# Kernel tuning notes

Measured on AMD Instinct MI355X. Metric: run time of the kernel, lower is better.

## Reference

```python
import jax, jax.numpy as jnp
from jax import lax
import numpy as np


D_MODEL = 1024
BATCH = 4
SEQ = 4096
DEPTH = 4

D_MIX = D_MODEL
D_CONV = D_MIX // 4
D_CONF = D_MIX // 4
D_DN = D_MIX // 2
DN_HEADS = 4
DN_HEAD_DIM = D_DN // DN_HEADS
SHORT_CONV_W = 3
CONF_CONV_W = 31
DN_CONV_W = 4
DN_CHUNK = 64
D_FF = ((8 * D_MODEL + 3 * 256 - 1) // (3 * 256)) * 256
IN_COLS = 3 * D_CONV + 2 * D_CONF + 4 * D_DN + 2 * DN_HEADS
N_MOD = 6
EPS = 1e-6


def rmsnorm(x, g):
    xf = x.astype(jnp.float32)
    y = xf * lax.rsqrt(jnp.mean(xf * xf, axis=-1, keepdims=True) + EPS)
    return y.astype(x.dtype) * g


def layernorm(x, g, b):
    xf = x.astype(jnp.float32)
    mu = jnp.mean(xf, axis=-1, keepdims=True)
    var = jnp.mean(jnp.square(xf - mu), axis=-1, keepdims=True)
    return ((xf - mu) * lax.rsqrt(var + 1e-5)).astype(x.dtype) * g + b


def causal_dwconv(x, w):
    K, C = w.shape
    xp = jnp.pad(x, ((0, 0), (K - 1, 0), (0, 0)))
    return lax.conv_general_dilated(xp, w[:, None, :].astype(x.dtype), window_strides=(1,), padding='VALID',
                                    dimension_numbers=('NWC', 'WIO', 'NWC'), feature_group_count=C)


def l2norm(x):
    return x * lax.rsqrt(jnp.sum(x * x, axis=-1, keepdims=True) + EPS)


def chunk_gated_delta_rule(q, k, v, g, beta):
    Bsz, T, H, Dk = q.shape
    C = DN_CHUNK
    N = T // C
    def to_chunks(t):
        return t.reshape(Bsz, N, C, H, -1).transpose(0, 3, 1, 2, 4)
    q = to_chunks(q) * (Dk ** -0.5)
    k = to_chunks(k)
    v = to_chunks(v)
    beta = beta.reshape(Bsz, N, C, H).transpose(0, 3, 1, 2)
    g = jnp.cumsum(g.reshape(Bsz, N, C, H).transpose(0, 3, 1, 2), axis=-1)
    causal = jnp.tril(jnp.ones((C, C), dtype=bool))
    strict = jnp.tril(jnp.ones((C, C), dtype=bool), -1)
    diff = g[..., :, None] - g[..., None, :]
    decay = jnp.where(causal, jnp.exp(jnp.where(causal, diff, 0.0)), 0.0)
    k_beta = k * beta[..., None]
    v_beta = v * beta[..., None]
    Lm = jnp.where(strict, jnp.einsum('bhncd,bhnsd->bhncs', k_beta, k) * decay, 0.0)
    eye = jnp.eye(C, dtype=q.dtype)
    Tm = lax.linalg.triangular_solve(eye + Lm, jnp.broadcast_to(eye, Lm.shape), left_side=True,
                                     lower=True, unit_diagonal=True)
    u = jnp.einsum('bhncs,bhnse->bhnce', Tm, v_beta)
    w = jnp.einsum('bhncs,bhnsd->bhncd', Tm, k_beta * jnp.exp(g)[..., None])
    qk = jnp.where(causal, jnp.einsum('bhncd,bhnsd->bhncs', q, k) * decay, 0.0)

    def step(S, inp):
        q_i, k_i, u_i, w_i, g_i, qk_i = inp
        v_new = u_i - jnp.einsum('bhcd,bhde->bhce', w_i, S)
        o = (jnp.einsum('bhcd,bhde->bhce', q_i * jnp.exp(g_i)[..., None], S)
             + jnp.einsum('bhcs,bhse->bhce', qk_i, v_new))
        g_last = g_i[..., -1]
        S = (S * jnp.exp(g_last)[..., None, None]
             + jnp.einsum('bhcd,bhce->bhde', k_i * jnp.exp(g_last[..., None] - g_i)[..., None], v_new))
        return S, o

    xs = tuple(jnp.moveaxis(t, 2, 0) for t in (q, k, u, w, g, qk))
    S0 = jnp.zeros((Bsz, H, Dk, v.shape[-1]), jnp.float32)
    _, o = lax.scan(step, S0, xs)
    return o.transpose(1, 0, 3, 2, 4).reshape(Bsz, T, H, -1)


def setup_inputs(seed: int = 0) -> dict:
    key = jax.random.key(seed)
    ks = jax.random.split(key, 24)
    f32 = jnp.float32
    def nrm(k, shape, scale):
        return jax.random.normal(k, shape, f32) * scale
    L, D = DEPTH, D_MODEL
    dt = jax.random.uniform(ks[13], (L, DN_HEADS), f32, minval=1e-3, maxval=0.1)
    return {
        'x': nrm(ks[0], (BATCH, SEQ, D), 1.0),
        'c': nrm(ks[1], (BATCH, D), 1.0),
        'w_ada': nrm(ks[2], (L, D, N_MOD * D), 0.5 * D ** -0.5),
        'b_ada': nrm(ks[3], (L, N_MOD * D), 0.02),
        'norm_mix_g': 1.0 + nrm(ks[4], (L, D), 0.02),
        'norm_ffn_g': 1.0 + nrm(ks[5], (L, D), 0.02),
        'w_in': nrm(ks[6], (L, D, IN_COLS), D ** -0.5),
        'conv_a_w': nrm(ks[7], (L, SHORT_CONV_W, D_CONV), SHORT_CONV_W ** -0.5),
        'conf_dw_w': nrm(ks[8], (L, CONF_CONV_W, D_CONF), CONF_CONV_W ** -0.5),
        'conf_dw_b': nrm(ks[9], (L, D_CONF), 0.02),
        'conf_ln_g': 1.0 + nrm(ks[10], (L, D_CONF), 0.02),
        'conf_ln_b': nrm(ks[11], (L, D_CONF), 0.02),
        'dn_conv_w': nrm(ks[12], (L, DN_CONV_W, 3 * D_DN), DN_CONV_W ** -0.5),
        'dn_a_log': jnp.log(jax.random.uniform(ks[14], (L, DN_HEADS), f32, minval=1.0, maxval=16.0)),
        'dn_dt_bias': dt + jnp.log(-jnp.expm1(-dt)),
        'dn_norm_g': 1.0 + nrm(ks[15], (L, DN_HEAD_DIM), 0.02),
        'w_out': nrm(ks[16], (L, D_MIX, D), D_MIX ** -0.5),
        'w_ffn_in': nrm(ks[17], (L, D, 2 * D_FF), D ** -0.5),
        'w_ffn_out': nrm(ks[18], (L, D_FF, D), D_FF ** -0.5),
        'final_norm_g': 1.0 + nrm(ks[19], (D,), 0.02),
    }


def reference(x, c, w_ada, b_ada, norm_mix_g, norm_ffn_g, w_in, conv_a_w, conf_dw_w, conf_dw_b,
              conf_ln_g, conf_ln_b, dn_conv_w, dn_a_log, dn_dt_bias, dn_norm_g, w_out,
              w_ffn_in, w_ffn_out, final_norm_g):
    Bsz, T, _ = x.shape
    c_act = jax.nn.silu(c)
    sizes = [D_CONV] * 3 + [D_CONF] * 2 + [D_DN] * 4 + [DN_HEADS] * 2
    split_idx = np.cumsum(sizes)[:-1].tolist()
    for l in range(DEPTH):
        mod = (c_act @ w_ada[l] + b_ada[l])[:, None, :]
        sh1, sc1, g1, sh2, sc2, g2 = jnp.split(mod, N_MOD, axis=-1)

        h = rmsnorm(x, norm_mix_g[l]) * (1.0 + sc1) + sh1
        proj = h @ w_in[l]
        (a_b, a_c, a_v, b_a, b_g, c_q, c_k, c_v, c_z, c_alpha, c_beta) = jnp.split(proj, split_idx, axis=-1)

        y_a = a_b * causal_dwconv(a_c * a_v, conv_a_w[l])

        u = b_a * jax.nn.sigmoid(b_g)
        u = causal_dwconv(u, conf_dw_w[l]) + conf_dw_b[l]
        y_b = jax.nn.silu(layernorm(u, conf_ln_g[l], conf_ln_b[l]))

        qkv = jax.nn.silu(causal_dwconv(jnp.concatenate([c_q, c_k, c_v], axis=-1), dn_conv_w[l]))
        q, k, v = jnp.split(qkv.astype(jnp.float32), 3, axis=-1)
        q = l2norm(q.reshape(Bsz, T, DN_HEADS, DN_HEAD_DIM))
        k = l2norm(k.reshape(Bsz, T, DN_HEADS, DN_HEAD_DIM))
        v = v.reshape(Bsz, T, DN_HEADS, DN_HEAD_DIM)
        gdec = -jnp.exp(dn_a_log[l].astype(jnp.float32)) * jax.nn.softplus(
            c_alpha.astype(jnp.float32) + dn_dt_bias[l].astype(jnp.float32))
        beta = jax.nn.sigmoid(c_beta.astype(jnp.float32))
        o = chunk_gated_delta_rule(q, k, v, gdec, beta).astype(x.dtype)
        z = c_z.reshape(Bsz, T, DN_HEADS, DN_HEAD_DIM)
        y_c = (rmsnorm(o, dn_norm_g[l]) * jax.nn.silu(z)).reshape(Bsz, T, D_DN)

        mix = jnp.concatenate([y_a, y_b, y_c], axis=-1) @ w_out[l]
        x = x + g1 * mix

        h = rmsnorm(x, norm_ffn_g[l]) * (1.0 + sc2) + sh2
        gate, up = jnp.split(h @ w_ffn_in[l], 2, axis=-1)
        x = x + g2 * ((jax.nn.silu(gate) * up) @ w_ffn_out[l])
    return rmsnorm(x, final_norm_g)
```

## Files before the change

### kernel.hip

```cpp
#include <hip/hip_runtime.h>
#include <hip/hip_cooperative_groups.h>
#include <cstdio>
namespace cg = cooperative_groups;

#ifndef ONE_LAUNCH
#define ONE_LAUNCH 1
#endif
#ifndef REPEAT_MASK
#define REPEAT_MASK 0
#endif

#define LAS __attribute__((address_space(3)))
typedef unsigned short bf16_t;
typedef short bf16x8 __attribute__((ext_vector_type(8)));
typedef float f32x4 __attribute__((ext_vector_type(4)));
typedef float f32x2 __attribute__((ext_vector_type(2)));
typedef unsigned u32x4 __attribute__((ext_vector_type(4)));
typedef unsigned u32x2 __attribute__((ext_vector_type(2)));
typedef __bf16 nbf16x2 __attribute__((ext_vector_type(2)));

constexpr int MTOK = 16384, DM = 1024, NL = 4, NB = 4, SEQ = 4096;
constexpr int NIN = 3336, NINP = 3584, DFF = 2816, NF1 = 2 * DFF, NMOD = 6 * DM;
constexpr int LDS_BYTES = 131072 + 64 + 6144 + 17408, LDS_BAR_OFF = 131072, LDS_CW_OFF = 131072 + 64, LDS_TF_OFF = LDS_CW_OFF + 6144;
constexpr int NPH = 1 + 9 * NL + 1;
// ... 258 lines not shown
                const int pn = nd0 >> 8, half = (nd0 >> 7) & 1, sub = nd0 & 127; ns0 = half * DFF + pn * 128 + sub;
                dst = (bf16_t*)(p.ws + WS_WF1) + (size_t)l * NF1 * DM; }
            else { r -= 2560; const int kt = r / 16, nt = r % 16; src = p.w_ffn_out + (size_t)l * DFF * DM; Ns = DM; Nvalid = DM; Kd = DFF; k0 = kt * 64; nd0 = nt * 64; ns0 = nd0;
                dst = (bf16_t*)(p.ws + WS_WF2) + (size_t)l * DM * DFF; }
            LAS float* tile = (LAS float*)L + tt * (64 * 65);
            const int kk = tid >> 4, c4 = (tid & 15) * 4;
            f32x4 v0 = {0.f, 0.f, 0.f, 0.f}, v1 = {0.f, 0.f, 0.f, 0.f};
            if (ns0 + c4 < Nvalid) { v0 = *(const f32x4*)(src + (size_t)(k0 + kk) * Ns + ns0 + c4); v1 = *(const f32x4*)(src + (size_t)(k0 + kk + 32) * Ns + ns0 + c4); }
            tile[kk * 65 + c4 + 0] = v0[0]; tile[kk * 65 + c4 + 1] = v0[1]; tile[kk * 65 + c4 + 2] = v0[2]; tile[kk * 65 + c4 + 3] = v0[3];
            tile[(kk + 32) * 65 + c4 + 0] = v1[0]; tile[(kk + 32) * 65 + c4 + 1] = v1[1]; tile[(kk + 32) * 65 + c4 + 2] = v1[2]; tile[(kk + 32) * 65 + c4 + 3] = v1[3];
            dstp[tt] = dst + (size_t)nd0 * Kd + k0; kd[tt] = Kd;
        }
        __syncthreads();
#pragma unroll
        for (int tt = 0; tt < 4; ++tt) {
            LAS float* tile = (LAS float*)L + tt * (64 * 65);
            const int nn = tid >> 3, k8 = (tid & 7) * 8; float f[8];
#pragma unroll
            for (int i = 0; i < 8; ++i) f[i] = tile[(k8 + i) * 65 + nn];
            *(u32x4*)(dstp[tt] + (size_t)nn * kd[tt] + k8) = pack8(f);
        }
    }
}

__device__ __forceinline__ void phase_norm(const int tidx, const float* xin, const float* g, const float* modl, int shoff, int scoff, bf16_t* hout) {
    const int wave = tidx >> 6, lane = tidx & 63;
    for (int row0 = (blockIdx.x * 8 + wave) * 2; row0 < MTOK; row0 += gridDim.x * 16) {
        const int b = row0 >> 12;
        f32x4 v[2][4], gg[4], sc[4], sh[4];
#pragma unroll
        for (int rr = 0; rr < 2; ++rr)
#pragma unroll
            for (int i = 0; i < 4; ++i) v[rr][i] = *(const f32x4*)(xin + (size_t)(row0 + rr) * DM + i * 256 + lane * 4);
#pragma unroll
        for (int i = 0; i < 4; ++i) { const int k = i * 256 + lane * 4;
            gg[i] = *(const f32x4*)(g + k); sc[i] = *(const f32x4*)(modl + (size_t)b * NMOD + scoff + k); sh[i] = *(const f32x4*)(modl + (size_t)b * NMOD + shoff + k); }
#pragma unroll
        for (int rr = 0; rr < 2; ++rr) {
            float ss = 0.f;
#pragma unroll
            for (int i = 0; i < 4; ++i) ss += v[rr][i][0] * v[rr][i][0] + v[rr][i][1] * v[rr][i][1] + v[rr][i][2] * v[rr][i][2] + v[rr][i][3] * v[rr][i][3];
            ss = wave_sum(ss);
            const float rinv = rsqrtf(ss * (1.f / DM) + 1e-6f);
#pragma unroll
            for (int i = 0; i < 4; ++i) { const int k = i * 256 + lane * 4;
                const f32x4 y = v[rr][i] * rinv * gg[i] * (sc[i] + 1.f) + sh[i];
                u32x2 w; w.x = pk2(y[0], y[1]); w.y = pk2(y[2], y[3]);
                *(u32x2*)(hout + (size_t)(row0 + rr) * DM + k) = w; }
        }
    }
}
__device__ __forceinline__ void phase_final(const int tidx, float* x, const float* g) {
    const int wave = tidx >> 6, lane = tidx & 63;
    for (int row0 = (blockIdx.x * 8 + wave) * 2; row0 < MTOK; row0 += gridDim.x * 16) {
        f32x4 v[2][4], gg[4];
#pragma unroll
        for (int rr = 0; rr < 2; ++rr)
#pragma unroll
            for (int i = 0; i < 4; ++i) v[rr][i] = *(const f32x4*)(x + (size_t)(row0 + rr) * DM + i * 256 + lane * 4);
#pragma unroll
        for (int i = 0; i < 4; ++i) gg[i] = *(const f32x4*)(g + i * 256 + lane * 4);
#pragma unroll
        for (int rr = 0; rr < 2; ++rr) {
            float ss = 0.f;
#pragma unroll
            for (int i = 0; i < 4; ++i) ss += v[rr][i][0] * v[rr][i][0] + v[rr][i][1] * v[rr][i][1] + v[rr][i][2] * v[rr][i][2] + v[rr][i][3] * v[rr][i][3];
            ss = wave_sum(ss);
            const float rinv = rsqrtf(ss * (1.f / DM) + 1e-6f);
#pragma unroll
            for (int i = 0; i < 4; ++i) *(f32x4*)(x + (size_t)(row0 + rr) * DM + i * 256 + lane * 4) = v[rr][i] * rinv * gg[i];
        }
    }
}

__device__ __forceinline__ void phase_dprep(const int tidx, const P& p, int l, LAS unsigned char* L) {
    LAS bf16_t* Qn = (LAS bf16_t*)(L + 0);
    LAS bf16_t* Kn = (LAS bf16_t*)(L + 17408);
    LAS bf16_t* KbgT = (LAS bf16_t*)(L + 34816);
    LAS bf16_t* KtlT = (LAS bf16_t*)(L + 53248);
    LAS bf16_t* VbT = (LAS bf16_t*)(L + 71680);
    LAS float* Lm = (LAS float*)(L + 90112);
    LAS bf16_t* Tm = (LAS bf16_t*)(L + 107520);
    LAS bf16_t* QKm = (LAS bf16_t*)(L + 116736);
    LAS float* gcs = (LAS float*)(L + 125952);
    LAS float* betas = gcs + 64;
    LAS float* cwl = (LAS float*)(L + LDS_CW_OFF);
    LAS float* Tf = (LAS float*)(L + LDS_TF_OFF);
    const bf16_t* proj = (const bf16_t*)(p.ws + WS_PROJ);
    float* alast = (float*)(p.ws + WS_ALAST);
    u32x4 rawA[7], rawB[7]; float cwreg[4], alpha_r = 0.f, beta_r = 0.f;
#define DP_ISSUE(it_, tid_) do { const int h_ = (it_) & 3, n_ = ((it_) >> 2) & 63, t0_ = ((it_) >> 8) * SEQ + n_ * 64; \
        const int tk0_ = (((tid_) >> 4) & 15) * 4, d0_ = ((tid_) & 15) * 8; \
        _Pragma("unroll") for (int rr = 0; rr < 7; ++rr) { const int pos = n_ * 64 + tk0_ - 3 + rr; \
            rawA[rr] = (u32x4){0u, 0u, 0u, 0u}; rawB[rr] = (u32x4){0u, 0u, 0u, 0u}; \
            if (pos >= 0) { const bf16_t* pr = proj + (size_t)(t0_ + tk0_ - 3 + rr) * NINP + 1280 + h_ * 128 + d0_; \
                rawA[rr] = *(const u32x4*)(pr + ((tid_) >> 8) * 512); \
                if ((tid_) < 256) rawB[rr] = *(const u32x4*)(pr + 1024); } } \
        if ((tid_) < 384) { _Pragma("unroll") for (int j = 0; j < 4; ++j) cwreg[j] = p.dn_conv_w[(size_t)(l * 4 + j) * 1536 + ((tid_) >> 7) * 512 + h_ * 128 + ((tid_) & 127)]; } \
        if (((tid_) >> 6) == 7) { const bf16_t* pr = proj + (size_t)(t0_ + ((tid_) & 63)) * NINP; alpha_r = bf2f(pr[2816 + h_]); beta_r = bf2f(pr[2820 + h_]); } } while (0)
    if ((int)blockIdx.x < 1024) DP_ISSUE((int)blockIdx.x, tidx);
    for (int item = blockIdx.x; item < 1024; item += gridDim.x) {
        __syncthreads();
        int tid = tidx; asm volatile("" : "+v"(tid));
        const int lane = tid & 63, wave = tid >> 6, r = lane & 15, q = lane >> 4;
        const int h = item & 3, n = (item >> 2) & 63, b = item >> 8;
        const int t0 = b * SEQ + n * 64;
        unsigned char* itp = p.ws + WS_DELTA + (size_t)item * ITEM_BYTES;
        const int run = (tid >> 4) & 15, d0 = (tid & 15) * 8, tk0 = run * 4, whichA = tid >> 8;
        if (tid < 384) {
#pragma unroll
            for (int j = 0; j < 4; ++j) cwl[j * 384 + tid] = cwreg[j];
        }
        if (wave == 7) {
            const float xx = alpha_r + p.dn_dt_bias[l * 4 + h];
            const float sp = fmaxf(xx, 0.f) + log1pf(__expf(-fabsf(xx)));
            float gc = -__expf(p.dn_a_log[l * 4 + h]) * sp;
#pragma unroll
            for (int o = 1; o < 64; o <<= 1) { const float tv = __shfl_up(gc, o); if (lane >= o) gc += tv; }
            gcs[lane] = gc; betas[lane] = sigmoid_f(beta_r);
        }
        __syncthreads();
        const float gl = gcs[63];
#pragma unroll
        for (int pass = 0; pass < 2; ++pass) {
            if (pass == 1 && tid >= 256) break;
            const int which = pass ? 2 : whichA;
            const LAS float* cw = cwl + which * 128 + d0;
            float y[4][8];
#pragma unroll
            for (int i = 0; i < 4; ++i)
#pragma unroll
                for (int d = 0; d < 8; ++d) y[i][d] = 0.f;
#pragma unroll
            for (int j = 0; j < 4; ++j) {
                const f32x4 w0 = *(const LAS f32x4*)(cw + j * 384), w1 = *(const LAS f32x4*)(cw + j * 384 + 4);
#pragma unroll
                for (int i = 0; i < 4; ++i) { float rf[8]; unpack8(pass ? rawB[i + j] : rawA[i + j], rf);
#pragma unroll
                    for (int d = 0; d < 4; ++d) { y[i][d] += w0[d] * rf[d]; y[i][4 + d] += w1[d] * rf[4 + d]; } }
            }
#pragma unroll
            for (int i = 0; i < 4; ++i) {
#pragma unroll
                for (int d = 0; d < 8; ++d) y[i][d] = silu_f(y[i][d]);
                if (which < 2) {
                    float ss = 0.f;
#pragma unroll
                    for (int d = 0; d < 8; ++d) ss += y[i][d] * y[i][d];
                    ss += __shfl_xor(ss, 1); ss += __shfl_xor(ss, 2); ss += __shfl_xor(ss, 4); ss += __shfl_xor(ss, 8);
                    float rinv = rsqrtf(ss + 1e-6f);
                    if (which == 0) rinv *= 0.08838834764831845f;
#pragma unroll
                    for (int d = 0; d < 8; ++d) y[i][d] *= rinv;
                }
            }
            if (which == 0) {
#pragma unroll
                for (int i = 0; i < 4; ++i) *(LAS u32x4*)(Qn + (tk0 + i) * 136 + d0) = pack8(y[i]);
            } else if (which == 1) {
                float f1[4], f2[4];
#pragma unroll
                for (int i = 0; i < 4; ++i) { const float gc = gcs[tk0 + i]; f1[i] = betas[tk0 + i] * __expf(gc); f2[i] = __expf(gl - gc); }
#pragma unroll
                for (int i = 0; i < 4; ++i) *(LAS u32x4*)(Kn + (tk0 + i) * 136 + d0) = pack8(y[i]);
#pragma unroll
                for (int d = 0; d < 8; ++d) {
                    u32x2 a, c; a.x = pk2(y[0][d] * f1[0], y[1][d] * f1[1]); a.y = pk2(y[2][d] * f1[2], y[3][d] * f1[3]); c.x = pk2(y[0][d] * f2[0], y[1][d] * f2[1]); c.y = pk2(y[2][d] * f2[2], y[3][d] * f2[3]);
                    *(LAS u32x2*)(KbgT + (d0 + d) * 72 + tk0) = a; *(LAS u32x2*)(KtlT + (d0 + d) * 72 + tk0) = c; }
            } else {
                float bt[4];
#pragma unroll
                for (int i = 0; i < 4; ++i) bt[i] = betas[tk0 + i];
#pragma unroll
                for (int d = 0; d < 8; ++d) { u32x2 a; a.x = pk2(y[0][d] * bt[0], y[1][d] * bt[1]); a.y = pk2(y[2][d] * bt[2], y[3][d] * bt[3]);
                    *(LAS u32x2*)(VbT + (d0 + d) * 72 + tk0) = a; }
            }
        }
        if (item + (int)gridDim.x < 1024) DP_ISSUE(item + (int)gridDim.x, tid);
        __syncthreads();
        {
            const int mat = wave >> 2, cb = wave & 3;
            LAS bf16_t* Asrc = mat ? Qn : Kn;
            bf16x8 a[4];
#pragma unroll
            for (int kb = 0; kb < 4; ++kb) a[kb] = *(LAS bf16x8*)(Asrc + (16 * cb + r) * 136 + 32 * kb + 8 * q);
#pragma unroll
            for (int sb = 0; sb < 4; ++sb) {
                f32x4 acc = {0.f, 0.f, 0.f, 0.f};
                if (sb <= cb) {
#pragma unroll
                    for (int kb = 0; kb < 4; ++kb) { const bf16x8 bb = *(LAS bf16x8*)(Kn + (16 * sb + r) * 136 + 32 * kb + 8 * q); acc = MFMA16(a[kb], bb, acc); }
                }
                const int s = 16 * sb + r; const float gs = gcs[s];
#pragma unroll
                for (int j = 0; j < 4; ++j) { const int c = 16 * cb + 4 * q + j; const float dec = __expf(gcs[c] - gs);
                    if (mat == 0) Lm[c * 68 + s] = (s < c) ? acc[j] * betas[c] * dec : 0.f;
                    else QKm[c * 72 + s] = f2bf((s <= c) ? acc[j] * dec : 0.f); }
            }
        }
        __syncthreads();
        if (wave < 4) {
            const int blk = wave, c = lane & 15;
            int zoff; asm volatile("v_mov_b32 %0, 0" : "=v"(zoff));
            LAS float* Lb = Lm + (16 * blk) * 68 + 16 * blk + zoff;
            float t[16];
            f32x4 rb[2][4];
            t[0] = (c == 0) ? 1.f : 0.f;
            rb[1][0] = *(LAS f32x4*)(Lb + 1 * 68);
#pragma unroll
            for (int i = 1; i < 16; ++i) {
                if (i + 1 < 16) {
#pragma unroll
                    for (int j4 = 0; j4 < (i + 4) / 4; ++j4) rb[(i + 1) & 1][j4] = *(LAS f32x4*)(Lb + (i + 1) * 68 + 4 * j4);
                }
                __builtin_amdgcn_sched_barrier(0);
                float acc0 = (i == c) ? 1.f : 0.f, acc1 = 0.f;
#pragma unroll
                for (int j = 0; j < i; ++j) { if (j & 1) acc1 -= rb[i & 1][j >> 2][j & 3] * t[j]; else acc0 -= rb[i & 1][j >> 2][j & 3] * t[j]; }
                t[i] = acc0 + acc1;
                __builtin_amdgcn_sched_barrier(0);
            }
            if (q == 0) {
#pragma unroll
                for (int i = 0; i < 16; ++i) { Tf[(16 * blk + i) * 68 + 16 * blk + c] = t[i]; Tm[(16 * blk + i) * 72 + 16 * blk + c] = f2bf(t[i]); }
            }
            for (int cb = blk + 1; cb < 4; ++cb) {
#pragma unroll
                for (int jj = 0; jj < 4; ++jj) Tm[(16 * blk + 4 * q + jj) * 72 + 16 * cb + r] = (bf16_t)0;
            }
        } else {
            if (wave == 4 && lane == 0) alast[item] = __expf(gl);
            for (int jb = wave - 4; jb < 40; jb += 4) {
                if (jb < 16) {
                    const int tb = jb >> 2, kb = jb & 3, tok = 16 * tb + r;
                    const u32x2 lo = *(LAS u32x2*)(Qn + tok * 136 + 32 * kb + 4 * q), hi = *(LAS u32x2*)(Qn + tok * 136 + 32 * kb + 16 + 4 * q);
                    const float e = __expf(gcs[tok]);
                    u32x4 w; w.x = pk2(lo16(lo.x) * e, hi16(lo.x) * e); w.y = pk2(lo16(lo.y) * e, hi16(lo.y) * e); w.z = pk2(lo16(hi.x) * e, hi16(hi.x) * e); w.w = pk2(lo16(hi.y) * e, hi16(hi.y) * e);
                    *(u32x4*)(itp + OFF_Q + (size_t)(jb * 64 + lane) * 16) = w;
                } else if (jb < 32) {
                    const int f = jb - 16, db = f >> 1, kb = f & 1, dk = 16 * db + r;
                    const u32x2 lo = *(LAS u32x2*)(KtlT + dk * 72 + 32 * kb + 4 * q), hi = *(LAS u32x2*)(KtlT + dk * 72 + 32 * kb + 16 + 4 * q);
                    u32x4 w; w.x = lo.x; w.y = lo.y; w.z = hi.x; w.w = hi.y;
                    *(u32x4*)(itp + OFF_KT + (size_t)(f * 64 + lane) * 16) = w;
                } else {
                    const int f = jb - 32, tb = f >> 1, kb = f & 1, tok = 16 * tb + r;
                    const u32x2 lo = *(LAS u32x2*)(QKm + tok * 72 + 32 * kb + 4 * q), hi = *(LAS u32x2*)(QKm + tok * 72 + 32 * kb + 16 + 4 * q);
                    u32x4 w; w.x = lo.x; w.y = lo.y; w.z = hi.x; w.w = hi.y;
                    *(u32x4*)(itp + OFF_QK + (size_t)(f * 64 + lane) * 16) = w;
                }
            }
        }
        __syncthreads();
#pragma unroll
        for (int d = 1; d < 4; ++d) {
            if (wave < 4 - d) {
                const int bj = wave, bi = wave + d;
                f32x4 M = {0.f, 0.f, 0.f, 0.f};
#pragma unroll
                for (int kk = 0; kk < d; ++kk) { const int bk = bj + kk;
#pragma unroll
                    for (int s = 0; s < 4; ++s) M = __builtin_amdgcn_mfma_f32_16x16x4f32(Lm[(16 * bi + r) * 68 + 16 * bk + 4 * s + q], Tf[(16 * bk + 4 * s + q) * 68 + 16 * bj + r], M, 0, 0, 0);
                }
                f32x4 Tn = {0.f, 0.f, 0.f, 0.f};
#pragma unroll
                for (int s = 0; s < 4; ++s) Tn = __builtin_amdgcn_mfma_f32_16x16x4f32(Tf[(16 * bi + r) * 68 + 16 * bi + 4 * q + s], M[s], Tn, 0, 0, 0);
#pragma unroll
                for (int jj = 0; jj < 4; ++jj) { Tf[(16 * bi + 4 * q + jj) * 68 + 16 * bj + r] = -Tn[jj]; Tm[(16 * bi + 4 * q + jj) * 72 + 16 * bj + r] = f2bf(-Tn[jj]); }
            }
            __syncthreads();
        }
        {
            const int s = wave;
            bf16x8 vb[2];
#pragma unroll
            for (int kb = 0; kb < 2; ++kb) vb[kb] = *(LAS bf16x8*)(VbT + (16 * s + r) * 72 + 32 * kb + 8 * q);
#pragma unroll
            for (int tb = 0; tb < 4; ++tb) {
                f32x4 acc = {0.f, 0.f, 0.f, 0.f};
#pragma unroll
                for (int kb = 0; kb < 2; ++kb) { const bf16x8 a = *(LAS bf16x8*)(Tm + (16 * tb + r) * 72 + 32 * kb + 8 * q); acc = MFMA16(a, vb[kb], acc); }
                *(f32x4*)(itp + OFF_U + (size_t)((s * 4 + tb) * 64 + lane) * 16) = acc;
            }
            const int kbp = wave & 3, tbh = wave >> 2;
            bf16x8 ka[2][2];
#pragma unroll
            for (int d = 0; d < 2; ++d)
#pragma unroll
                for (int kb = 0; kb < 2; ++kb) ka[d][kb] = *(LAS bf16x8*)(KbgT + (16 * (2 * kbp + d) + r) * 72 + 32 * kb + 8 * q);
#pragma unroll
            for (int tt = 0; tt < 2; ++tt) {
                const int tb = 2 * tbh + tt;
                f32x4 a0 = {0.f, 0.f, 0.f, 0.f}, a1 = {0.f, 0.f, 0.f, 0.f};
#pragma unroll
                for (int kb = 0; kb < 2; ++kb) { const bf16x8 tf = *(LAS bf16x8*)(Tm + (16 * tb + r) * 72 + 32 * kb + 8 * q); a0 = MFMA16(ka[0][kb], tf, a0); a1 = MFMA16(ka[1][kb], tf, a1); }
                u32x4 w; w.x = pk2(a0[0], a0[1]); w.y = pk2(a0[2], a0[3]); w.z = pk2(a1[0], a1[1]); w.w = pk2(a1[2], a1[3]);
                *(u32x4*)(itp + OFF_W + (size_t)((tb * 4 + kbp) * 64 + lane) * 16) = w;
            }
        }
    }
}

__device__ __forceinline__ void mixer_a(const int tidx, const P& p, int l, int blk, int nblk) {
    const bf16_t* proj = (const bf16_t*)(p.ws + WS_PROJ); bf16_t* ycat = (bf16_t*)(p.ws + WS_YCAT);
    for (int unit = blk * 512 + tidx; unit < MTOK * 32; unit += nblk * 512) {
        const int t = unit >> 5, c0 = (unit & 31) * 8, pos = t & (SEQ - 1);
        float acc[8];
#pragma unroll
        for (int i = 0; i < 8; ++i) acc[i] = 0.f;
#pragma unroll
        for (int j = 0; j < 3; ++j) {
            if (pos - 2 + j >= 0) {
                const bf16_t* pr = proj + (size_t)(t - 2 + j) * NINP;
                float fc[8], fv[8]; unpack8(*(const u32x4*)(pr + 256 + c0), fc); unpack8(*(const u32x4*)(pr + 512 + c0), fv);
                const float* wp = p.conv_a_w + (size_t)(l * 3 + j) * 256 + c0;
                const f32x4 w0 = *(const f32x4*)wp, w1 = *(const f32x4*)(wp + 4);
#pragma unroll
                for (int i = 0; i < 4; ++i) { acc[i] += w0[i] * fc[i] * fv[i]; acc[4 + i] += w1[i] * fc[4 + i] * fv[4 + i]; }
            }
        }
        float fb[8]; unpack8(*(const u32x4*)(proj + (size_t)t * NINP + c0), fb);
#pragma unroll
        for (int i = 0; i < 8; ++i) acc[i] *= fb[i];
        *(u32x4*)(ycat + (size_t)t * DM + c0) = pack8(acc);
    }
}
__device__ __forceinline__ void mixer_b(const int tidx, const P& p, int l, int blk, int nblk, LAS unsigned char* L) {
    const bf16_t* proj = (const bf16_t*)(p.ws + WS_PROJ); bf16_t* ycat = (bf16_t*)(p.ws + WS_YCAT);
    LAS float* ut = (LAS float*)L;
    LAS float* co = (LAS float*)(L + 63488);
    const int tid = tidx, wave = tid >> 6, lane = tid & 63;
    for (int run = blk; run < MTOK / 32; run += nblk) {
        __syncthreads();
        const int t0 = run * 32, pos0 = t0 & (SEQ - 1);
        {
            u32x4 ra[4], rg[4];
#pragma unroll
            for (int it = 0; it < 4; ++it) { const int idx = tid + 512 * it, rr = idx >> 5, c0 = (idx & 31) * 8;
                ra[it] = (u32x4){0u, 0u, 0u, 0u}; rg[it] = (u32x4){0u, 0u, 0u, 0u};
                if (idx < 62 * 32 && pos0 - 30 + rr >= 0) { const bf16_t* pr = proj + (size_t)(t0 - 30 + rr) * NINP; ra[it] = *(const u32x4*)(pr + 768 + c0); rg[it] = *(const u32x4*)(pr + 1024 + c0); } }
#pragma unroll
            for (int it = 0; it < 4; ++it) { const int idx = tid + 512 * it, rr = idx >> 5, c0 = (idx & 31) * 8;
                if (idx < 62 * 32) { float fa[8], fg[8], u[8]; unpack8(ra[it], fa); unpack8(rg[it], fg);
#pragma unroll
                    for (int i = 0; i < 8; ++i) u[i] = fa[i] * sigmoid_f(fg[i]);
                    *(LAS f32x4*)(ut + rr * 256 + c0) = (f32x4){u[0], u[1], u[2], u[3]}; *(LAS f32x4*)(ut + rr * 256 + c0 + 4) = (f32x4){u[4], u[5], u[6], u[7]}; } }
        }
        __syncthreads();
        {
            const int c = tid & 255, half = tid >> 8;
            float w[31], win[46];
#pragma unroll
            for (int j = 0; j < 31; ++j) w[j] = p.conf_dw_w[(size_t)(l * 31 + j) * 256 + c];
            const float bias = p.conf_dw_b[l * 256 + c];
#pragma unroll
            for (int k = 0; k < 46; ++k) win[k] = ut[(half * 16 + k) * 256 + c];
#pragma unroll
            for (int tt = 0; tt < 16; ++tt) { float acc = bias;
#pragma unroll
                for (int j = 0; j < 31; ++j) acc += w[j] * win[tt + j];
                co[(half * 16 + tt) * 256 + c] = acc; }
        }
        __syncthreads();
#pragma unroll
        for (int i = 0; i < 4; ++i) {
            const int tl = wave * 4 + i;
            const f32x4 v = *(LAS f32x4*)(co + tl * 256 + lane * 4);
            const float mean = wave_sum(v[0] + v[1] + v[2] + v[3]) * (1.f / 256.f);
            const f32x4 d = v - mean;
            const float var = wave_sum(d[0] * d[0] + d[1] * d[1] + d[2] * d[2] + d[3] * d[3]) * (1.f / 256.f);
            const float rs = rsqrtf(var + 1e-5f);
            const f32x4 gg = *(const f32x4*)(p.conf_ln_g + l * 256 + lane * 4), bb = *(const f32x4*)(p.conf_ln_b + l * 256 + lane * 4);
            const f32x4 y = d * rs * gg + bb;
            u32x2 wv; wv.x = pk2(silu_f(y[0]), silu_f(y[1])); wv.y = pk2(silu_f(y[2]), silu_f(y[3]));
            *(u32x2*)(ycat + (size_t)(t0 + tl) * DM + 256 + lane * 4) = wv;
        }
    }
}

constexpr int SCAN_BLOCKS = 128, SCAN_BUF = 64512;
__device__ __forceinline__ void phase_scan(const int tidx, const P& p, int l, LAS unsigned char* L) {
    const int tid = tidx, lane = tid & 63, wave = tid >> 6, r = lane & 15, q = lane >> 4;
    if ((int)blockIdx.x >= SCAN_BLOCKS) {
        const int blk = blockIdx.x - SCAN_BLOCKS, nblk = gridDim.x - SCAN_BLOCKS;
        mixer_a(tidx, p, l, blk, nblk);
        mixer_b(tidx, p, l, blk, nblk, L);
        __syncthreads();
        {
            pg8::Gemm g{(const bf16_t*)(p.ws + WS_H), (const bf16_t*)(p.ws + WS_WIN) + ((size_t)l * NINP + 3072) * DM, MTOK, 512, DM}; pg8::StaticOrder S; S.init(MTOK, 512, nblk, blk);
            pg8::EpiProj E{(bf16_t*)(p.ws + WS_PROJ) + 3072, NINP}; pg8::gemm_phase<pg8::EpiProj>(tidx, L, g, S, E);
        }
        if (l + 1 < NL) prep_transposes(tidx, p, L, l + 1, l + 2, blk, nblk);
        return;
    }
    const int item = blockIdx.x, xcd = item & 7, jj = item >> 3, s = jj & 7, bh = xcd * 2 + (jj >> 3), b = bh >> 2, h = bh & 3;
    const unsigned char* dl = p.ws + WS_DELTA;
    const float* alast = (const float*)(p.ws + WS_ALAST);
    bf16_t* obuf = (bf16_t*)(p.ws + WS_YCAT);
#define SB_ __builtin_amdgcn_sched_barrier(0)
#define SCAN_COMPUTE(buf, n_) do { \
            const float al = __builtin_bit_cast(float, __builtin_amdgcn_readlane(__builtin_bit_cast(int, al_all), (n_))); \
            const LAS bf16x8* Wf = (const LAS bf16x8*)((buf) + OFF_W) + lane; const LAS bf16x8* Qf = (const LAS bf16x8*)((buf) + OFF_Q) + lane; \
            const LAS bf16x8* Kf = (const LAS bf16x8*)((buf) + OFF_KT) + lane; const LAS bf16x8* QKf = (const LAS bf16x8*)((buf) + OFF_QK) + lane; \
            const LAS f32x4* Uf = (const LAS f32x4*)((buf) + OFF_U) + lane; \
            bf16x8 g0[8], g1[8]; f32x4 Uv[4]; \
            _Pragma("unroll") for (int f = 0; f < 8; ++f) g0[f] = Wf[((f >> 1) * 4 + (f & 1)) * 64];                \
            _Pragma("unroll") for (int f = 0; f < 8; ++f) g1[f] = Wf[((f >> 1) * 4 + 2 + (f & 1)) * 64];            \
            bf16x8 Sb[4]; \
            _Pragma("unroll") for (int kb = 0; kb < 4; ++kb) { u32x4 w; w.x = pk2(S[2 * kb][0], S[2 * kb][1]); w.y = pk2(S[2 * kb][2], S[2 * kb][3]); w.z = pk2(S[2 * kb + 1][0], S[2 * kb + 1][1]); w.w = pk2(S[2 * kb + 1][2], S[2 * kb + 1][3]); \
                Sb[kb] = __builtin_bit_cast(bf16x8, w); } \
            f32x4 Pv[4], O[4]; \
            _Pragma("unroll") for (int tb = 0; tb < 4; ++tb) { Pv[tb] = (f32x4){0.f, 0.f, 0.f, 0.f}; O[tb] = (f32x4){0.f, 0.f, 0.f, 0.f}; } \
            SB_; \
            _Pragma("unroll") for (int f = 0; f < 8; ++f) Pv[f >> 1] = MFMA16(g0[f], Sb[f & 1], Pv[f >> 1]); \
            _Pragma("unroll") for (int f = 0; f < 8; ++f) g0[f] = Qf[((f >> 1) * 4 + (f & 1)) * 64]; \
            SB_; \
            _Pragma("unroll") for (int f = 0; f < 8; ++f) Pv[f >> 1] = MFMA16(g1[f], Sb[2 + (f & 1)], Pv[f >> 1]); \
            _Pragma("unroll") for (int f = 0; f < 8; ++f) g1[f] = Qf[((f >> 1) * 4 + 2 + (f & 1)) * 64]; \
            _Pragma("unroll") for (int tb = 0; tb < 4; ++tb) Uv[tb] = Uf[tb * 64]; \
            SB_; \
            _Pragma("unroll") for (int f = 0; f < 8; ++f) O[f >> 1] = MFMA16(g0[f], Sb[f & 1], O[f >> 1]); \
            _Pragma("unroll") for (int f = 0; f < 8; ++f) g0[f] = Kf[(f * 2) * 64];                                  \
            SB_; \
            _Pragma("unroll") for (int f = 0; f < 8; ++f) O[f >> 1] = MFMA16(g1[f], Sb[2 + (f & 1)], O[f >> 1]); \
            _Pragma("unroll") for (int f = 0; f < 8; ++f) g1[f] = Kf[(f * 2 + 1) * 64];                              \
            _Pragma("unroll") for (int tb = 0; tb < 4; ++tb) Pv[tb] = Uv[tb] - Pv[tb]; \
            bf16x8 Vb[2]; \
            _Pragma("unroll") for (int kb = 0; kb < 2; ++kb) { u32x4 w; w.x = pk2(Pv[2 * kb][0], Pv[2 * kb][1]); w.y = pk2(Pv[2 * kb][2], Pv[2 * kb][3]); w.z = pk2(Pv[2 * kb + 1][0], Pv[2 * kb + 1][1]); w.w = pk2(Pv[2 * kb + 1][2], Pv[2 * kb + 1][3]); \
                Vb[kb] = __builtin_bit_cast(bf16x8, w); } \
            _Pragma("unroll") for (int db = 0; db < 8; ++db) S[db] = S[db] * al; \
            SB_; \
            _Pragma("unroll") for (int f = 0; f < 8; ++f) S[f] = MFMA16(g0[f], Vb[0], S[f]); \
            _Pragma("unroll") for (int f = 0; f < 8; ++f) if (f != 1 && f != 3) g0[f] = QKf[f * 64];                  \
            SB_; \
            _Pragma("unroll") for (int f = 0; f < 8; ++f) S[f] = MFMA16(g1[f], Vb[1], S[f]); \
            SB_; \
            _Pragma("unroll") for (int f = 0; f < 8; ++f) if (f != 1 && f != 3) O[f >> 1] = MFMA16(g0[f], Vb[f & 1], O[f >> 1]); \
            bf16_t* op = obuf + (size_t)(b * SEQ + (n_) * 64 + 4 * q) * DM + 512 + h * 128 + 16 * s + r; \
            _Pragma("unroll") for (int tb = 0; tb < 4; ++tb) \
                _Pragma("unroll") for (int j = 0; j < 4; ++j) op[(size_t)(16 * tb + j) * DM] = f2bf(O[tb][j]); \
        } while (0)
#define SCAN_BAR() do { asm volatile("s_waitcnt lgkmcnt(0)" ::: "memory"); __builtin_amdgcn_s_barrier(); asm volatile("" ::: "memory"); } while (0)
    LAS unsigned char* buf0 = L; LAS unsigned char* buf1 = L + SCAN_BUF;
    if (wave == 0) {
        const float al_all = alast[(b * 64 + lane) * 4 + h];
        f32x4 S[8];
#pragma unroll
        for (int i = 0; i < 8; ++i) S[i] = (f32x4){0.f, 0.f, 0.f, 0.f};
        SCAN_BAR();
        __builtin_amdgcn_s_setprio(3);
#pragma unroll 1
        for (int n = 0; n < 64; n += 2) {
            SCAN_COMPUTE(buf0, n);
            SCAN_BAR();
            SCAN_COMPUTE(buf1, n + 1);
            SCAN_BAR();
        }
        __builtin_amdgcn_s_setprio(0);
    } else {
        const int ct = tid - 64;
        const int off8 = (ct < 256) ? (OFF_U + s * 4096 + ct * 16) : ((ct - 256) * 16);
        const unsigned char* dlb = dl + (size_t)((b * 64) * 4 + h) * ITEM_BYTES;
        u32x4 R0[9], R1[9], R2[9], R3[9];
#define SCAN_LOAD(regs, n_) do { const int nn_ = ((n_) < 64) ? (n_) : 63; const unsigned char* itp_ = dlb + (size_t)nn_ * (4 * ITEM_BYTES); \
        _Pragma("unroll") for (int i_ = 0; i_ < 8; ++i_) regs[i_] = *(const u32x4*)(itp_ + (ct + 448 * i_) * 16); \
        regs[8] = *(const u32x4*)(itp_ + off8); __builtin_amdgcn_sched_barrier(0); } while (0)
#define SCAN_STORE(regs, buf_) do { _Pragma("unroll") for (int i_ = 0; i_ < 9; ++i_) *(LAS u32x4*)((buf_) + (ct + 448 * i_) * 16) = regs[i_]; } while (0)
        SCAN_LOAD(R0, 0); SCAN_LOAD(R1, 1); SCAN_LOAD(R2, 2); SCAN_LOAD(R3, 3);
        SCAN_STORE(R0, buf0);
        SCAN_BAR();
#pragma unroll 1
        for (int n = 0; n < 64; n += 4) {
            SCAN_LOAD(R0, n + 4); SCAN_STORE(R1, buf1); SCAN_BAR();
            SCAN_LOAD(R1, n + 5); SCAN_STORE(R2, buf0); SCAN_BAR();
            SCAN_LOAD(R2, n + 6); SCAN_STORE(R3, buf1); SCAN_BAR();
            SCAN_LOAD(R3, n + 7); SCAN_STORE(R0, buf0); SCAN_BAR();
        }
    }
#undef SCAN_COMPUTE
#undef SB_
#undef SCAN_BAR
#undef SCAN_LOAD
#undef SCAN_STORE
}

__device__ __forceinline__ void phase_onorm(const int tidx, const P& p, int l) {
    const bf16_t* proj = (const bf16_t*)(p.ws + WS_PROJ); bf16_t* ycat = (bf16_t*)(p.ws + WS_YCAT);
    const int sub = tidx & 15, d0 = sub * 8;
    const f32x4 g0 = *(const f32x4*)(p.dn_norm_g + l * 128 + d0), g1 = *(const f32x4*)(p.dn_norm_g + l * 128 + d0 + 4);
    for (int unit0 = (blockIdx.x * 32 + (tidx >> 4)) * 2; unit0 < MTOK * 4; unit0 += gridDim.x * 64) {
        u32x4 orw[2], zr[2];
#pragma unroll
        for (int uu = 0; uu < 2; ++uu) { const int t = (unit0 + uu) >> 2, h = (unit0 + uu) & 3;
            orw[uu] = *(const u32x4*)(ycat + (size_t)t * DM + 512 + h * 128 + d0);
            zr[uu] = *(const u32x4*)(proj + (size_t)t * NINP + 3072 + h * 128 + d0); }
#pragma unroll
        for (int uu = 0; uu < 2; ++uu) { const int t = (unit0 + uu) >> 2, h = (unit0 + uu) & 3;
            float o[8]; unpack8(orw[uu], o);
            float ss = 0.f;
#pragma unroll
            for (int i = 0; i < 8; ++i) ss += o[i] * o[i];
            ss += __shfl_xor(ss, 1); ss += __shfl_xor(ss, 2); ss += __shfl_xor(ss, 4); ss += __shfl_xor(ss, 8);
            const float rinv = rsqrtf(ss * (1.f / 128.f) + 1e-6f);
            float z[8]; unpack8(zr[uu], z);
            float y[8];
#pragma unroll
            for (int i = 0; i < 4; ++i) { y[i] = o[i] * rinv * g0[i] * silu_f(z[i]); y[4 + i] = o[4 + i] * rinv * g1[i] * silu_f(z[4 + i]); }
            *(u32x4*)(ycat + (size_t)t * DM + 512 + h * 128 + d0) = pack8(y); }
    }
}

#define XB_TMO      128
#define XB_XCNT(j)  (256  + 64 * (j))
#define XB_XSUB(j)  (1280 + 64 * (j))
#define XB_XGEN(j)  (2304 + 64 * (j))
#define XB_TOP      3328
#define XB_TOPGEN   3392
#define XCD_BAR_WORDS 3456
#define XB_SPIN_CAP (1u << 22)
__device__ __forceinline__ unsigned xb_ld(unsigned* p)              { return __hip_atomic_load(p, __ATOMIC_RELAXED, __HIP_MEMORY_SCOPE_AGENT); }
__device__ __forceinline__ unsigned xb_add(unsigned* p, unsigned v) { return __hip_atomic_fetch_add(p, v, __ATOMIC_RELAXED, __HIP_MEMORY_SCOPE_AGENT); }
__device__ __forceinline__ unsigned xb_xcc_id() { return (unsigned)__builtin_amdgcn_s_getreg((3 << 11) | 20) & 0xFu; }
#define XB_SPIN(cond, bar) do { unsigned _sp = 0; while (cond) { __builtin_amdgcn_s_sleep(1); \
    if ((++_sp & 255u) == 0u) { if (xb_ld(&(bar)[XB_TMO])) break; if (_sp > XB_SPIN_CAP) { atomicAdd(&(bar)[XB_TMO], 1u); break; } } } } while (0)
struct XcdBarrier { unsigned* bar; unsigned x; volatile LAS unsigned* st; };
__device__ __forceinline__ XcdBarrier xcd_barrier_post(unsigned* bar, volatile LAS unsigned* st) {
    XcdBarrier b; b.bar = bar; b.x = xb_xcc_id(); b.st = st;
    if (threadIdx.x == 0) (void)xb_add(&bar[XB_XCNT(b.x)], 1u);
    return b;
}
__device__ __forceinline__ void xcd_barrier_complete(unsigned* bar, unsigned x, unsigned& nloc, unsigned& nx) {
    const unsigned G = gridDim.x * gridDim.y * gridDim.z;
    unsigned sum, cnt, mine, sp = 0u;
    for (;;) {
        sum = 0u; cnt = 0u; mine = 0u;
#pragma unroll
        for (unsigned j = 0; j < 16; ++j) { const unsigned c = xb_ld(&bar[XB_XCNT(j)]); sum += c; cnt += (c > 0u) ? 1u : 0u; mine = (j == x) ? c : mine; }
        if (sum == G) break;
        __builtin_amdgcn_s_sleep(1);
        if ((++sp & 255u) == 0u) { if (xb_ld(&bar[XB_TMO])) break; if (sp > XB_SPIN_CAP) { atomicAdd(&bar[XB_TMO], 1u); break; } }
    }
    nloc = mine > 0u ? mine : 1u; nx = cnt > 0u ? cnt : 1u;
}
__device__ __forceinline__ void xcd_barrier(const XcdBarrier& b) {
    asm volatile("s_waitcnt vmcnt(0)" ::: "memory");
    __syncthreads();
    if (threadIdx.x == 0) {
        unsigned* bar = b.bar;
        __builtin_amdgcn_s_waitcnt(0);
        unsigned nloc = b.st[0], nx = b.st[1];
        if (nloc == 0u) { xcd_barrier_complete(bar, b.x, nloc, nx); b.st[0] = nloc; b.st[1] = nx; }
        const unsigned old = xb_add(&bar[XB_XSUB(b.x)], 1u);
        const unsigned gen = old / nloc;
        if (old + 1u == (gen + 1u) * nloc) {
            __builtin_amdgcn_fence(__ATOMIC_RELEASE, "agent");
            asm volatile("s_waitcnt vmcnt(0)" ::: "memory");
            const unsigned og = xb_add(&bar[XB_TOP], 1u);
            const unsigned tg = og / nx;
            if (og + 1u == (tg + 1u) * nx) xb_add(&bar[XB_TOPGEN], 1u);
            else XB_SPIN(xb_ld(&bar[XB_TOPGEN]) == tg, bar);
            __builtin_amdgcn_fence(__ATOMIC_ACQUIRE, "agent");
            xb_add(&bar[XB_XGEN(b.x)], 1u);
            asm volatile("s_waitcnt vmcnt(0)" ::: "memory");
        } else {
            XB_SPIN(xb_ld(&bar[XB_XGEN(b.x)]) == gen, bar);
            __builtin_amdgcn_fence(__ATOMIC_ACQUIRE, "agent");
            asm volatile("s_waitcnt vmcnt(0)" ::: "memory");
        }
    }
    __syncthreads();
}

template <int KIND>
__device__ __forceinline__ void run_kind(const int tidx, const P& p, int l, LAS unsigned char* L) {
    const float* modl = (const float*)(p.ws + WS_MOD) + (size_t)l * NB * NMOD;
    bf16_t* hbuf = (bf16_t*)(p.ws + WS_H); bf16_t* ycat = (bf16_t*)(p.ws + WS_YCAT); bf16_t* proj = (bf16_t*)(p.ws + WS_PROJ);
    const float* xin = (l == 0) ? p.x : p.out;
    if constexpr (KIND == 0) phase_prep(tidx, p, L);
    if constexpr (KIND == 1) phase_norm(tidx, xin, p.norm_mix_g + l * DM, modl, 0, DM, hbuf);
    if constexpr (KIND == 2) { pg8::Gemm g{hbuf, (const bf16_t*)(p.ws + WS_WIN) + (size_t)l * NINP * DM, MTOK, 3072, DM}; pg8::StaticOrder S; S.init(MTOK, 3072, gridDim.x, blockIdx.x);
        pg8::EpiProj E{proj, NINP}; pg8::gemm_phase<pg8::EpiProj>(tidx, L, g, S, E); }
    if constexpr (KIND == 3) phase_dprep(tidx, p, l, L);
    if constexpr (KIND == 4) phase_scan(tidx, p, l, L);
    if constexpr (KIND == 5) phase_onorm(tidx, p, l);
    if constexpr (KIND == 6) { pg8::Gemm g{ycat, (const bf16_t*)(p.ws + WS_WOUT) + (size_t)l * DM * DM, MTOK, DM, DM}; pg8::StaticOrder S; S.init(MTOK, DM, gridDim.x, blockIdx.x);
        pg8::EpiResid E{xin, p.out, modl + 2 * DM}; pg8::gemm_phase<pg8::EpiResid>(tidx, L, g, S, E); }
    if constexpr (KIND == 7) phase_norm(tidx, p.out, p.norm_ffn_g + l * DM, modl, 3 * DM, 4 * DM, hbuf);
    if constexpr (KIND == 8) { pg8::Gemm g{hbuf, (const bf16_t*)(p.ws + WS_WF1) + (size_t)l * NF1 * DM, MTOK, NF1, DM}; pg8::StaticOrder S; S.init(MTOK, NF1, gridDim.x, blockIdx.x);
        pg8::EpiSwiGLU E{proj}; pg8::gemm_phase<pg8::EpiSwiGLU>(tidx, L, g, S, E); }
    if constexpr (KIND == 9) { pg8::Gemm g{proj, (const bf16_t*)(p.ws + WS_WF2) + (size_t)l * DM * DFF, MTOK, DM, DFF}; pg8::StaticOrder S; S.init(MTOK, DM, gridDim.x, blockIdx.x);
        pg8::EpiResid E{p.out, p.out, modl + 5 * DM}; pg8::gemm_phase<pg8::EpiResid>(tidx, L, g, S, E); }
    if constexpr (KIND == 10) phase_final(tidx, p.out, p.final_norm_g);
}
__host__ __device__ inline void phase_decode(int ph, int& kind, int& l) {
    if (ph == 0) { kind = 0; l = 0; } else if (ph == NPH - 1) { kind = 10; l = 0; } else { l = (ph - 1) / 9; kind = 1 + (ph - 1) % 9; }
}

#if ONE_LAUNCH
__global__ void __launch_bounds__(512, 2) hymba_fwd(P p) {
    extern __shared__ __attribute__((aligned(16))) unsigned char lds_raw[];
    LAS unsigned char* L = (LAS unsigned char*)lds_raw;
    cg::grid_group grid = cg::this_grid();
    if (threadIdx.x < 16) ((LAS unsigned*)(L + LDS_BAR_OFF))[threadIdx.x] = 0u;
    __syncthreads();
    const XcdBarrier bar = xcd_barrier_post((unsigned*)(p.ws + WS_BAR), (volatile LAS unsigned*)(L + LDS_BAR_OFF));
    for (int ph = p.ph_lo; ph < p.ph_hi; ++ph) {
        if (p.ph_hi > NPH) grid.sync();
        if (ph > p.ph_lo) xcd_barrier(bar);
        int kind, l; phase_decode(ph, kind, l);
        int tidx = threadIdx.x; asm volatile("" : "+v"(tidx));
#if REPEAT_MASK
        if ((REPEAT_MASK >> kind) & 1) {
            switch (kind) { case 1: run_kind<1>(tidx, p, l, L); break; case 2: run_kind<2>(tidx, p, l, L); break; case 3: run_kind<3>(tidx, p, l, L); break; case 4: run_kind<4>(tidx, p, l, L); break;
                case 5: run_kind<5>(tidx, p, l, L); break; case 7: run_kind<7>(tidx, p, l, L); break; case 8: run_kind<8>(tidx, p, l, L); break; default: break; }
            __syncthreads();
        }
#endif
        switch (kind) {
        case 0: run_kind<0>(tidx, p, l, L); break; case 1: run_kind<1>(tidx, p, l, L); break; case 2: run_kind<2>(tidx, p, l, L); break; case 3: run_kind<3>(tidx, p, l, L); break;
        case 4: run_kind<4>(tidx, p, l, L); break; case 5: run_kind<5>(tidx, p, l, L); break; case 6: run_kind<6>(tidx, p, l, L); break; case 7: run_kind<7>(tidx, p, l, L); break;
        case 8: run_kind<8>(tidx, p, l, L); break; case 9: run_kind<9>(tidx, p, l, L); break; default: run_kind<10>(tidx, p, l, L); break;
        }
    }
}
#define LAUNCH_FN(kind) ((const void*)hymba_fwd)
#else
template <int KIND> __global__ void __launch_bounds__(512, 2) hymba_ph(P p) {
    extern __shared__ __attribute__((aligned(16))) unsigned char lds_raw[];
    run_kind<KIND>((int)threadIdx.x, p, p.ph_hi, (LAS unsigned char*)lds_raw);
}
static const void* ph_fn(int kind) {
    switch (kind) { case 0: return (const void*)hymba_ph<0>; case 1: return (const void*)hymba_ph<1>; case 2: return (const void*)hymba_ph<2>; case 3: return (const void*)hymba_ph<3>;
        case 4: return (const void*)hymba_ph<4>; case 5: return (const void*)hymba_ph<5>; case 6: return (const void*)hymba_ph<6>; case 7: return (const void*)hymba_ph<7>;
        case 8: return (const void*)hymba_ph<8>; case 9: return (const void*)hymba_ph<9>; default: return (const void*)hymba_ph<10>; }
}
#define LAUNCH_FN(kind) ph_fn(kind)
#endif

extern "C" void kernel_launch(void* const* d_in, const int* in_sizes, int n_in, void* d_out, int out_size, void* d_ws, size_t ws_size, hipStream_t stream) {
    static int grid = 0;
    if (grid == 0) {
        if (n_in != 20 || out_size != MTOK * DM || ws_size < WS_END) { fprintf(stderr, "kernel_launch: unexpected problem (n_in %d out %d ws %zu need %zu)\n", n_in, out_size, ws_size, (size_t)WS_END); grid = -1; return; }
        int dev = 0, cus = 0, per_cu = 0;
        (void)hipGetDevice(&dev); (void)hipDeviceGetAttribute(&cus, hipDeviceAttributeMultiprocessorCount, dev);
        for (int k = 0; k <= 10; ++k)
            if (hipFuncSetAttribute(LAUNCH_FN(k), hipFuncAttributeMaxDynamicSharedMemorySize, LDS_BYTES) != hipSuccess) { fprintf(stderr, "kernel_launch: hipFuncSetAttribute failed\n"); grid = -1; return; }
#if ONE_LAUNCH
        if (hipOccupancyMaxActiveBlocksPerMultiprocessor(&per_cu, (const void*)hymba_fwd, 512, LDS_BYTES) != hipSuccess || per_cu < 1) { fprintf(stderr, "kernel_launch: occupancy query failed (%d)\n", per_cu); (void)hipGetLastError(); per_cu = 1; }
#else
        per_cu = 1;
#endif
        grid = cus * per_cu;
        if (grid < SCAN_BLOCKS + 32) { fprintf(stderr, "kernel_launch: grid %d too small\n", grid); grid = -1; return; }
    }
    if (grid < 0) return;
    P p{};
    const float** pp = (const float**)&p;
    for (int i = 0; i < 20; ++i) pp[i] = (const float*)d_in[i];
    p.out = (float*)d_out; p.ws = (unsigned char*)d_ws;
#if ONE_LAUNCH
    p.ph_lo = 0; p.ph_hi = NPH;
    if (hipMemsetAsync((unsigned char*)d_ws + WS_BAR, 0, 16384, stream) != hipSuccess) { fprintf(stderr, "kernel_launch: memset of the barrier words failed\n"); return; }
    void* args[] = {&p};
    hipError_t e = hipLaunchCooperativeKernel((const void*)hymba_fwd, dim3(grid), dim3(512), args, LDS_BYTES, stream);
    if (e != hipSuccess) fprintf(stderr, "cooperative launch failed: %s (grid %d)\n", hipGetErrorString(e), grid);
#else
    for (int ph = 0; ph < NPH; ++ph) { int kind, l; phase_decode(ph, kind, l); p.ph_lo = kind; p.ph_hi = l; void* args[] = {&p};
        (void)hipLaunchKernel(ph_fn(kind), dim3(grid), dim3(512), args, LDS_BYTES, stream); }
#endif
}
```

Measured before the change: 2.647 ms.

## Batch mixer_a loads and move weight transposes into FFN GEMM tail blocks

mixer_a now processes two units per thread, issuing all global loads for both before computing, to raise memory-level parallelism. The next-layer prep_transposes work moves out of the scan phase into the FFN-in GEMM phase, where blocks left idle by the last partial wave of tiles run it. This shortens the scan-phase side path. If the tile count divides the grid evenly, the old placement is kept. The cost is more register pressure in mixer_a and some dependence on grid size.

```diff
diff --git a/kernel.hip b/kernel.hip
--- a/kernel.hip
+++ b/kernel.hip
@@ -584,26 +584,33 @@
 
 __device__ __forceinline__ void mixer_a(const int tidx, const P& p, int l, int blk, int nblk) {
     const bf16_t* proj = (const bf16_t*)(p.ws + WS_PROJ); bf16_t* ycat = (bf16_t*)(p.ws + WS_YCAT);
-    for (int unit = blk * 512 + tidx; unit < MTOK * 32; unit += nblk * 512) {
-        const int t = unit >> 5, c0 = (unit & 31) * 8, pos = t & (SEQ - 1);
-        float acc[8];
-#pragma unroll
-        for (int i = 0; i < 8; ++i) acc[i] = 0.f;
-#pragma unroll
-        for (int j = 0; j < 3; ++j) {
-            if (pos - 2 + j >= 0) {
-                const bf16_t* pr = proj + (size_t)(t - 2 + j) * NINP;
-                float fc[8], fv[8]; unpack8(*(const u32x4*)(pr + 256 + c0), fc); unpack8(*(const u32x4*)(pr + 512 + c0), fv);
-                const float* wp = p.conv_a_w + (size_t)(l * 3 + j) * 256 + c0;
-                const f32x4 w0 = *(const f32x4*)wp, w1 = *(const f32x4*)(wp + 4);
-#pragma unroll
-                for (int i = 0; i < 4; ++i) { acc[i] += w0[i] * fc[i] * fv[i]; acc[4 + i] += w1[i] * fc[4 + i] * fv[4 + i]; }
-            }
-        }
-        float fb[8]; unpack8(*(const u32x4*)(proj + (size_t)t * NINP + c0), fb);
-#pragma unroll
-        for (int i = 0; i < 8; ++i) acc[i] *= fb[i];
-        *(u32x4*)(ycat + (size_t)t * DM + c0) = pack8(acc);
+    const int stride = nblk * 512;
+    for (int unit0 = blk * 512 + tidx; unit0 < MTOK * 32; unit0 += 2 * stride) {
+        u32x4 rc[2][3], rv[2][3], rb[2];
+#pragma unroll
+        for (int uu = 0; uu < 2; ++uu) { const int unit = unit0 + uu * stride; const bool ok = unit < MTOK * 32;
+            const int t = unit >> 5, c0 = (unit & 31) * 8, pos = t & (SEQ - 1);
+#pragma unroll
+            for (int j = 0; j < 3; ++j) { rc[uu][j] = (u32x4){0u, 0u, 0u, 0u}; rv[uu][j] = (u32x4){0u, 0u, 0u, 0u};
+                if (ok && pos - 2 + j >= 0) { const bf16_t* pr = proj + (size_t)(t - 2 + j) * NINP; rc[uu][j] = *(const u32x4*)(pr + 256 + c0); rv[uu][j] = *(const u32x4*)(pr + 512 + c0); } }
+            rb[uu] = (u32x4){0u, 0u, 0u, 0u};
+            if (ok) rb[uu] = *(const u32x4*)(proj + (size_t)t * NINP + c0); }
+#pragma unroll
+        for (int uu = 0; uu < 2; ++uu) { const int unit = unit0 + uu * stride;
+            if (unit < MTOK * 32) { const int t = unit >> 5, c0 = (unit & 31) * 8;
+                float acc[8];
+#pragma unroll
+                for (int i = 0; i < 8; ++i) acc[i] = 0.f;
+#pragma unroll
+                for (int j = 0; j < 3; ++j) { float fc[8], fv[8]; unpack8(rc[uu][j], fc); unpack8(rv[uu][j], fv);
+                    const float* wp = p.conv_a_w + (size_t)(l * 3 + j) * 256 + c0;
+                    const f32x4 w0 = *(const f32x4*)wp, w1 = *(const f32x4*)(wp + 4);
+#pragma unroll
+                    for (int i = 0; i < 4; ++i) { acc[i] += w0[i] * fc[i] * fv[i]; acc[4 + i] += w1[i] * fc[4 + i] * fv[4 + i]; } }
+                float fb[8]; unpack8(rb[uu], fb);
+#pragma unroll
+                for (int i = 0; i < 8; ++i) acc[i] *= fb[i];
+                *(u32x4*)(ycat + (size_t)t * DM + c0) = pack8(acc); } }
     }
 }
 __device__ __forceinline__ void mixer_b(const int tidx, const P& p, int l, int blk, int nblk, LAS unsigned char* L) {
@@ -671,7 +678,7 @@
             pg8::Gemm g{(const bf16_t*)(p.ws + WS_H), (const bf16_t*)(p.ws + WS_WIN) + ((size_t)l * NINP + 3072) * DM, MTOK, 512, DM}; pg8::StaticOrder S; S.init(MTOK, 512, nblk, blk);
             pg8::EpiProj E{(bf16_t*)(p.ws + WS_PROJ) + 3072, NINP}; pg8::gemm_phase<pg8::EpiProj>(tidx, L, g, S, E);
         }
-        if (l + 1 < NL) prep_transposes(tidx, p, L, l + 1, l + 2, blk, nblk);
+        if (l + 1 < NL && ((MTOK / 256) * (NF1 / 256)) % (int)gridDim.x == 0) prep_transposes(tidx, p, L, l + 1, l + 2, blk, nblk);
         return;
     }
     const int item = blockIdx.x, xcd = item & 7, jj = item >> 3, s = jj & 7, bh = xcd * 2 + (jj >> 3), b = bh >> 2, h = bh & 3;
@@ -868,7 +875,9 @@
         pg8::EpiResid E{xin, p.out, modl + 2 * DM}; pg8::gemm_phase<pg8::EpiResid>(tidx, L, g, S, E); }
     if constexpr (KIND == 7) phase_norm(tidx, p.out, p.norm_ffn_g + l * DM, modl, 3 * DM, 4 * DM, hbuf);
     if constexpr (KIND == 8) { pg8::Gemm g{hbuf, (const bf16_t*)(p.ws + WS_WF1) + (size_t)l * NF1 * DM, MTOK, NF1, DM}; pg8::StaticOrder S; S.init(MTOK, NF1, gridDim.x, blockIdx.x);
-        pg8::EpiSwiGLU E{proj}; pg8::gemm_phase<pg8::EpiSwiGLU>(tidx, L, g, S, E); }
+        pg8::EpiSwiGLU E{proj}; pg8::gemm_phase<pg8::EpiSwiGLU>(tidx, L, g, S, E);
+        const int rem = S.nwg % (int)gridDim.x;
+        if (l + 1 < NL && rem != 0 && (int)blockIdx.x >= rem) prep_transposes(tidx, p, L, l + 1, l + 2, (int)blockIdx.x - rem, (int)gridDim.x - rem); }
     if constexpr (KIND == 9) { pg8::Gemm g{proj, (const bf16_t*)(p.ws + WS_WF2) + (size_t)l * DM * DFF, MTOK, DM, DFF}; pg8::StaticOrder S; S.init(MTOK, DM, gridDim.x, blockIdx.x);
         pg8::EpiResid E{p.out, p.out, modl + 5 * DM}; pg8::gemm_phase<pg8::EpiResid>(tidx, L, g, S, E); }
     if constexpr (KIND == 10) phase_final(tidx, p.out, p.final_norm_g);
```

After: 2.647 ms. About the same (-0.0%).
